# Kernel tuning notes

Hardware: AMD Instinct MI355X
Metric: run time of the kernel (lower is better)

Reference implementation:

```python
import jax
import jax.numpy as jnp
from jax import lax

D_MODEL = 1024
BATCH = 2
SEQ = 8192
DEPTH = 2

GRID_W = 64
CTX_LEN = 256
EPS = 1e-6

LSTM_HEADS = 4
LSTM_DIM = 128
LSTM_WIDTH = LSTM_HEADS * LSTM_DIM
LSTM_CONV = 5
LSTM_CHUNK = 128

ATTN_HEADS = 8
ATTN_KV_HEADS = 2
ATTN_GROUP = ATTN_HEADS // ATTN_KV_HEADS
ATTN_DIM = 64
ATTN_WINDOW = 128
ATTN_BLOCK = 128
ROPE_BASE = 10000.0

AB_SPLITS = (LSTM_WIDTH, LSTM_WIDTH, LSTM_WIDTH, LSTM_WIDTH, 4 * LSTM_HEADS,
             ATTN_HEADS * ATTN_DIM, ATTN_KV_HEADS * ATTN_DIM, ATTN_KV_HEADS * ATTN_DIM)
AB_IN = sum(AB_SPLITS)
AB_OFFSETS = tuple(sum(AB_SPLITS[:i + 1]) for i in range(len(AB_SPLITS) - 1))
AB_MIX = LSTM_WIDTH + ATTN_HEADS * ATTN_DIM

GM_CHUNK = 128
GM_GROUPS = 8
GM_HALF = 2 * D_MODEL

N_EXPERTS = 16
EC_FACTOR = 2
D_EXPERT = D_MODEL


def rmsnorm(x, g):
    xf = x.astype(jnp.float32)
    y = xf * lax.rsqrt(jnp.mean(xf * xf, axis=-1, keepdims=True) + EPS)
    return (y * g.astype(jnp.float32)).astype(x.dtype)


def layernorm(x, g, b):
    xf = x.astype(jnp.float32)
    mu = jnp.mean(xf, axis=-1, keepdims=True)
    var = jnp.mean(jnp.square(xf - mu), axis=-1, keepdims=True)
    return ((xf - mu) * lax.rsqrt(var + EPS) * g.astype(jnp.float32) + b.astype(jnp.float32)).astype(x.dtype)


def adaln(cond, w, b):
    m = jax.nn.silu(cond) @ w + b
    return jnp.split(m[..., None, :], 6, axis=-1)


def modulate(x, g, shift, scale):
    return rmsnorm(x, g) * (1 + scale) + shift


def axial_rope(n, dim):
    rows = n // GRID_W
    row = jnp.repeat(jnp.arange(rows), GRID_W).astype(jnp.float32)
    col = jnp.tile(jnp.arange(GRID_W), rows).astype(jnp.float32)
    nf = dim // 4
    inv = ROPE_BASE ** (-jnp.arange(nf, dtype=jnp.float32) / nf)
    ang = jnp.concatenate([row[:, None] * inv, col[:, None] * inv], axis=-1)
    return jnp.cos(ang), jnp.sin(ang)


def apply_rope(x, cos, sin):
    x1, x2 = jnp.split(x.astype(jnp.float32), 2, axis=-1)
    c = cos[None, :, None, :]
    s = sin[None, :, None, :]
    return jnp.concatenate([x1 * c - x2 * s, x2 * c + x1 * s], axis=-1).astype(x.dtype)


def centred_depthwise_conv(x, w):
    return lax.conv_general_dilated(
        x, w[:, None, :].astype(x.dtype), window_strides=(1,),
        padding=[(LSTM_CONV // 2, LSTM_CONV // 2)],
        dimension_numbers=('NWC', 'WIO', 'NWC'), feature_group_count=x.shape[-1])


def zero_state(batch):
    return (jnp.zeros((batch, LSTM_HEADS, LSTM_DIM, LSTM_DIM), jnp.float32),
            jnp.zeros((batch, LSTM_HEADS, LSTM_DIM), jnp.float32),
            jnp.zeros((batch, LSTM_HEADS), jnp.float32))


def mlstm_state_update(state, k, v, logi, logf):
    cm, nv, m = state
    b = jnp.cumsum(logf, axis=-1)
    g = b[..., -1]
    w = g[..., None] - b + logi
    m_new = jnp.maximum(g + m, jnp.max(w, axis=-1))
    decay = jnp.exp(g + m - m_new)
    wt = jnp.exp(w - m_new[..., None])
    c_new = decay[..., None, None] * cm + jnp.einsum('bhl,bhlv,bhlk->bhvk', wt, v, k)
    n_new = decay[..., None] * nv + jnp.einsum('bhl,bhlk->bhk', wt, k)
    return (c_new, n_new, m_new)


def mlstm_chunk(state, q, k, v, logi, logf):
    cm, nv, m = state
    length = q.shape[-2]
    b = jnp.cumsum(logf, axis=-1)
    order = jnp.tril(jnp.ones((length, length), bool))
    log_d = jnp.where(order, b[..., :, None] - b[..., None, :] + logi[..., None, :], -jnp.inf)
    log_inter = b + m[..., None]
    m_row = jnp.maximum(log_inter, jnp.max(log_d, axis=-1))
    s = jnp.einsum('bhqd,bhkd->bhqk', q, k) * jnp.exp(log_d - m_row[..., None])
    a = jnp.exp(log_inter - m_row)
    num = jnp.einsum('bhqk,bhkv->bhqv', s, v) + a[..., None] * jnp.einsum('bhvk,bhqk->bhqv', cm, q)
    den = jnp.sum(s, axis=-1) + a * jnp.einsum('bhk,bhqk->bhq', nv, q)
    h = num / jnp.maximum(jnp.abs(den), jnp.exp(-m_row))[..., None]
    return mlstm_state_update(state, k, v, logi, logf), h


def mlstm_scan(q, k, v, logi, logf, state0):
    bsz, heads, n, d = q.shape
    nc = n // LSTM_CHUNK

    def to_chunks(t):
        t = t.reshape(t.shape[:2] + (nc, LSTM_CHUNK) + t.shape[3:])
        return jnp.moveaxis(t, 2, 0)

    state, h = lax.scan(lambda st, xs: mlstm_chunk(st, *xs), state0,
                        tuple(to_chunks(t) for t in (q, k, v, logi, logf)))
    return jnp.moveaxis(h, 0, 2).reshape(bsz, heads, n, d), state


def mlstm_inputs(aq, ak, av, ag, conv_w, gate_b):
    bsz, n, _ = aq.shape
    qk = jax.nn.silu(centred_depthwise_conv(jnp.concatenate([aq, ak], axis=-1), conv_w))
    q, k = jnp.split(qk, 2, axis=-1)
    heads = lambda t: t.reshape(bsz, n, LSTM_HEADS, LSTM_DIM).transpose(0, 2, 1, 3).astype(jnp.float32)
    gates = (ag + gate_b).astype(jnp.float32).reshape(bsz, n, 4, LSTM_HEADS).transpose(2, 0, 3, 1)
    fwd = (gates[0], jax.nn.log_sigmoid(gates[1]))
    bwd = (gates[2], jax.nn.log_sigmoid(gates[3]))
    return heads(q), heads(k) * LSTM_DIM ** -0.5, heads(av), fwd, bwd


def mlstm_output(h, o, g):
    bsz, heads, n, d = h.shape
    h = h.transpose(0, 2, 1, 3)
    h = h * lax.rsqrt(jnp.mean(h * h, axis=-1, keepdims=True) + EPS)
    h = h.reshape(bsz, n, heads * d) * g.astype(jnp.float32)
    return (h * jax.nn.sigmoid(o.astype(jnp.float32))).astype(o.dtype)


def window_attn(q, k, v, kc, vc, sink):
    bsz, n = q.shape[0], q.shape[1]
    nb = n // ATTN_BLOCK
    nctx = kc.shape[1]
    qb = q.reshape(bsz, nb, ATTN_BLOCK, ATTN_KV_HEADS, ATTN_GROUP, ATTN_DIM)

    def windows(t):
        tp = jnp.pad(t, ((0, 0), (ATTN_BLOCK, ATTN_BLOCK), (0, 0), (0, 0)))
        tp = tp.reshape(bsz, nb + 2, ATTN_BLOCK, ATTN_KV_HEADS, ATTN_DIM)
        return jnp.concatenate([tp[:, :-2], tp[:, 1:-1], tp[:, 2:]], axis=2)

    kw, vw = windows(k), windows(v)
    qpos = jnp.arange(nb)[:, None] * ATTN_BLOCK + jnp.arange(ATTN_BLOCK)[None]
    kpos = jnp.arange(nb)[:, None] * ATTN_BLOCK - ATTN_BLOCK + jnp.arange(3 * ATTN_BLOCK)[None]
    valid = ((jnp.abs(qpos[:, :, None] - kpos[:, None, :]) <= ATTN_WINDOW)
             & (kpos[:, None, :] >= 0) & (kpos[:, None, :] < n))
    scale = ATTN_DIM ** -0.5
    s_loc = jnp.einsum('bnqgrd,bnkgd->bngrqk', qb, kw).astype(jnp.float32) * scale
    s_loc = jnp.where(valid[None, :, None, None], s_loc, -jnp.inf)
    s_ctx = jnp.einsum('bnqgrd,bcgd->bngrqc', qb, kc).astype(jnp.float32) * scale
    s_sink = jnp.broadcast_to(sink.reshape(ATTN_KV_HEADS, ATTN_GROUP).astype(jnp.float32)[None, None, :, :, None, None],
                              s_loc.shape[:-1] + (1,))
    p = jax.nn.softmax(jnp.concatenate([s_loc, s_ctx, s_sink], axis=-1), axis=-1).astype(v.dtype)
    w3 = 3 * ATTN_BLOCK
    out = (jnp.einsum('bngrqk,bnkgd->bnqgrd', p[..., :w3], vw)
           + jnp.einsum('bngrqc,bcgd->bnqgrd', p[..., w3:w3 + nctx], vc))
    return out.reshape(bsz, n, ATTN_HEADS * ATTN_DIM)


def context_attn(q, k, v, sink):
    bsz, nctx = q.shape[0], q.shape[1]
    qg = q.reshape(bsz, nctx, ATTN_KV_HEADS, ATTN_GROUP, ATTN_DIM)
    s = jnp.einsum('bqgrd,bkgd->bgrqk', qg, k).astype(jnp.float32) * ATTN_DIM ** -0.5
    s_sink = jnp.broadcast_to(sink.reshape(ATTN_KV_HEADS, ATTN_GROUP).astype(jnp.float32)[None, :, :, None, None],
                              s.shape[:-1] + (1,))
    p = jax.nn.softmax(jnp.concatenate([s, s_sink], axis=-1), axis=-1).astype(v.dtype)
    out = jnp.einsum('bgrqk,bkgd->bqgrd', p[..., :nctx], v)
    return out.reshape(bsz, nctx, ATTN_HEADS * ATTN_DIM)


def mixer_ab(hx, hc, ctx_needed, w_in, conv_w, gate_b, head_g, sink, w_out, cos, sin):
    bsz, n, _ = hx.shape
    nctx = hc.shape[1]
    aqx, akx, avx, aox, agx, bqx, bkx, bvx = jnp.split(hx @ w_in, AB_OFFSETS, axis=-1)
    aqc, akc, avc, aoc, agc, bqc, bkc, bvc = jnp.split(hc @ w_in, AB_OFFSETS, axis=-1)
    rev = lambda t: jnp.flip(t, axis=2)

    qx, kx, vx, fx, bx = mlstm_inputs(aqx, akx, avx, agx, conv_w, gate_b)
    qc, kc, vc, fc, bc = mlstm_inputs(aqc, akc, avc, agc, conv_w, gate_b)
    zero = zero_state(bsz)
    if ctx_needed:
        hcf, st_f = mlstm_scan(qc, kc, vc, fc[0], fc[1], zero)
        hcb, st_b = mlstm_scan(rev(qc), rev(kc), rev(vc), rev(bc[0]), rev(bc[1]), zero)
    else:
        st_f = mlstm_state_update(zero, kc, vc, fc[0], fc[1])
        st_b = mlstm_state_update(zero, rev(kc), rev(vc), rev(bc[0]), rev(bc[1]))
    hxf, _ = mlstm_scan(qx, kx, vx, fx[0], fx[1], st_f)
    hxb, _ = mlstm_scan(rev(qx), rev(kx), rev(vx), rev(bx[0]), rev(bx[1]), st_b)
    a_x = mlstm_output(hxf + rev(hxb), aox, head_g)

    q_lat = apply_rope(bqx.reshape(bsz, n, ATTN_HEADS, ATTN_DIM), cos, sin)
    k_lat = apply_rope(bkx.reshape(bsz, n, ATTN_KV_HEADS, ATTN_DIM), cos, sin)
    v_lat = bvx.reshape(bsz, n, ATTN_KV_HEADS, ATTN_DIM)
    k_ctx = bkc.reshape(bsz, nctx, ATTN_KV_HEADS, ATTN_DIM)
    v_ctx = bvc.reshape(bsz, nctx, ATTN_KV_HEADS, ATTN_DIM)
    b_x = window_attn(q_lat, k_lat, v_lat, k_ctx, v_ctx, sink)

    y_x = jnp.concatenate([a_x, b_x], axis=-1) @ w_out
    y_c = None
    if ctx_needed:
        a_c = mlstm_output(hcf + rev(hcb), aoc, head_g)
        b_c = context_attn(bqc.reshape(bsz, nctx, ATTN_HEADS, ATTN_DIM), k_ctx, v_ctx, sink)
        y_c = jnp.concatenate([a_c, b_c], axis=-1) @ w_out
    return y_x, y_c


def mixer_chunk_gmlp(h, w_in, ln_g, ln_b, w_s, b_s, w_out):
    bsz, n, _ = h.shape
    u, v = jnp.split(jax.nn.gelu(h @ w_in), 2, axis=-1)
    v = layernorm(v, ln_g, ln_b).reshape(bsz, n // GM_CHUNK, GM_CHUNK, GM_GROUPS, GM_HALF // GM_GROUPS)
    v = jnp.einsum('gpq,bnqgc->bnpgc', w_s, v) + b_s.T[None, None, :, :, None]
    return (u * v.reshape(bsz, n, GM_HALF)) @ w_out


def ec_moe(h, w_router, w_gate, w_up, w_down):
    n, d = h.shape[1], h.shape[2]
    cap = max(1, EC_FACTOR * n // N_EXPERTS)
    aff = jax.nn.softmax((h @ w_router).astype(jnp.float32), axis=-1)
    gate, idx = lax.top_k(jnp.swapaxes(aff, 1, 2), cap)
    xe = jax.vmap(lambda hb, ib: hb[ib])(h, idx)
    hid = jax.nn.silu(jnp.einsum('becd,edf->becf', xe, w_gate)) * jnp.einsum('becd,edf->becf', xe, w_up)
# ... rest of the reference not shown
```

## Files before the change

### kernel.hip

```cpp
#include <hip/hip_runtime.h>
#include <hip/hip_cooperative_groups.h>
#include <cstdio>
namespace cg = cooperative_groups;

#define DI __device__ __forceinline__
typedef unsigned short bf16_t;
using bf16x8 = __attribute__((ext_vector_type(8))) short;
using s16x4 = __attribute__((ext_vector_type(4))) short;
using f32x16 = __attribute__((ext_vector_type(16))) float;
#define MFMA(a, b, c) __builtin_amdgcn_mfma_f32_32x32x16_bf16((a), (b), (c), 0, 0, 0)

#ifndef COOP
#define COOP 1
#endif

constexpr int DM = 1024, NBAT = 2, SEQ = 8192, NTOK = NBAT * SEQ, CTXL = 256, NROW = NTOK + NBAT * CTXL;
constexpr int PLD = 2816;
constexpr int NSTEP = 66;
constexpr float EPS = 1e-6f;

constexpr size_t al256(size_t x) { return (x + 255) & ~(size_t)255; }
constexpr size_t O_BAR = 0;
constexpr size_t O_WIN = 16384;
constexpr size_t O_WOUT = O_WIN + al256((size_t)PLD * 1024 * 2);
// ... 226 lines not shown
    const int v = (MODE == 1 && row >= NTOK) ? 2 : (row >> 13);
    const float* sh = modv + (layer * 3 + v) * 6144 + (which ? 3 : 0) * 1024;
    const float* sc = sh + 1024;
    float4 xv[4];
    float ss = 0.f;
#pragma unroll
    for (int i = 0; i < 4; ++i) xv[i] = nx[i];
    if (row + rstride < nrows) {
      const float* s1_ = MOD_SRC(row + rstride);
#pragma unroll
      for (int i = 0; i < 4; ++i) nx[i] = *(const float4*)(s1_ + (i * 64 + lane) * 4);
    }
    if (COMB) {
      float4 ca[4];
      moe_combine_row(p, row, lane, ca);
      const float* g2 = modv + ((layer - 1) * 3 + v) * 6144 + 5 * 1024;
#pragma unroll
      for (int i = 0; i < 4; ++i) {
        const float4 gg = *(const float4*)(g2 + (i * 64 + lane) * 4);
        xv[i].x += gg.x * ca[i].x; xv[i].y += gg.y * ca[i].y; xv[i].z += gg.z * ca[i].z; xv[i].w += gg.w * ca[i].w;
        *(float4*)(p.out + (size_t)row * 1024 + (i * 64 + lane) * 4) = xv[i];
      }
    }
#pragma unroll
    for (int i = 0; i < 4; ++i) ss += xv[i].x * xv[i].x + xv[i].y * xv[i].y + xv[i].z * xv[i].z + xv[i].w * xv[i].w;
    ss = wsum(ss);
    const float rstd = rsqrtf(ss * (1.f / 1024.f) + EPS);
    float4 yv[4];
#pragma unroll
    for (int i = 0; i < 4; ++i) {
      const int col = (i * 64 + lane) * 4;
      const float4 g4 = *(const float4*)(gn + col), s4 = *(const float4*)(sh + col), c4 = *(const float4*)(sc + col);
      float4 y;
      y.x = xv[i].x * rstd * g4.x * (1.f + c4.x) + s4.x;
      y.y = xv[i].y * rstd * g4.y * (1.f + c4.y) + s4.y;
      y.z = xv[i].z * rstd * g4.z * (1.f + c4.z) + s4.z;
      y.w = xv[i].w * rstd * g4.w * (1.f + c4.w) + s4.w;
      yv[i] = y;
      uint2 o; o.x = pack2(y.x, y.y); o.y = pack2(y.z, y.w);
      *(uint2*)(HA + (size_t)row * 1024 + col) = o;
    }
    if (MODE != 0) {
      float mine = 0.f;
#pragma unroll 1
      for (int e4 = 0; e4 < 16; e4 += 4) {
        float pe0 = 0.f, pe1 = 0.f, pe2 = 0.f, pe3 = 0.f;
#pragma unroll
        for (int i = 0; i < 4; ++i) {
          const float* wp = wt + e4 * 1024 + (i * 64 + lane) * 4;
          const float4 wa = *(const float4*)(wp), wb = *(const float4*)(wp + 1024), wc = *(const float4*)(wp + 2048), wd = *(const float4*)(wp + 3072);
          pe0 += yv[i].x * wa.x + yv[i].y * wa.y + yv[i].z * wa.z + yv[i].w * wa.w;
          pe1 += yv[i].x * wb.x + yv[i].y * wb.y + yv[i].z * wb.z + yv[i].w * wb.w;
          pe2 += yv[i].x * wc.x + yv[i].y * wc.y + yv[i].z * wc.z + yv[i].w * wc.w;
          pe3 += yv[i].x * wd.x + yv[i].y * wd.y + yv[i].z * wd.z + yv[i].w * wd.w;
        }
#pragma unroll
        for (int o = 32; o > 0; o >>= 1) {
          const float q0 = __shfl_xor(pe0, o), q1 = __shfl_xor(pe1, o), q2 = __shfl_xor(pe2, o), q3 = __shfl_xor(pe3, o);
          pe0 += q0; pe1 += q1; pe2 += q2; pe3 += q3;
        }
        const int el = (lane & 15) - e4;
        mine = el == 0 ? pe0 : (el == 1 ? pe1 : (el == 2 ? pe2 : (el == 3 ? pe3 : mine)));
      }
      const int e = lane & 15;
      if (MODE == 1) {
        float val = mine + p.ab_gate_b[e];
        if (((e >> 2) & 1) == 1) val = logsigf(val);
        if (lane < 16) ((float*)(p.ws + O_GL))[(size_t)row * 16 + lane] = val;
      } else {
        float mx = mine;
#pragma unroll
        for (int o = 8; o > 0; o >>= 1) mx = fmaxf(mx, __shfl_xor(mx, o));
        const float ex = expf(mine - mx);
        float sum = ex;
#pragma unroll
        for (int o = 8; o > 0; o >>= 1) sum += __shfl_xor(sum, o);
        if (lane < 16) ((float*)(p.ws + O_AFF))[((size_t)(row >> 13) * 16 + lane) * 8192 + (row & 8191)] = ex / sum;
        if (lane < 16) ((int*)(p.ws + O_INV))[(size_t)row * 16 + lane] = 0;
      }
    }
  }
}

template <class Epi>
DI void gemm_tile(const bf16_t* (&ap)[4], const bf16_t* (&bp)[4], int K, char* smem, Epi&& epi) {
  bf16_t* sA = (bf16_t*)smem;
  bf16_t* sB = sA + 2 * 128 * 72;
  const int t = tid(), lane = t & 63, w = t >> 6, wm = w >> 1, wn = w & 1, r = lane & 31, hh = lane >> 5;
  const int lrow = t >> 3, lcol = (t & 7) * 8;
  const bf16_t* a0p = ap[0]; const bf16_t* a1p = ap[1]; const bf16_t* a2p = ap[2]; const bf16_t* a3p = ap[3];
  const bf16_t* b0p = bp[0]; const bf16_t* b1p = bp[1]; const bf16_t* b2p = bp[2]; const bf16_t* b3p = bp[3];
  f32x16 acc00 = fzero(), acc01 = fzero(), acc10 = fzero(), acc11 = fzero();
  uint4 ra0 = *(const uint4*)a0p, ra1 = *(const uint4*)a1p, ra2 = *(const uint4*)a2p, ra3 = *(const uint4*)a3p;
  uint4 rb0 = *(const uint4*)b0p, rb1 = *(const uint4*)b1p, rb2 = *(const uint4*)b2p, rb3 = *(const uint4*)b3p;
  const int so = lrow * 72 + lcol;
  *(uint4*)(sA + so) = ra0; *(uint4*)(sA + so + 32 * 72) = ra1; *(uint4*)(sA + so + 64 * 72) = ra2; *(uint4*)(sA + so + 96 * 72) = ra3;
  *(uint4*)(sB + so) = rb0; *(uint4*)(sB + so + 32 * 72) = rb1; *(uint4*)(sB + so + 64 * 72) = rb2; *(uint4*)(sB + so + 96 * 72) = rb3;
  __syncthreads();
  const int KT = K >> 6;
  for (int kt = 0; kt < KT; ++kt) {
    const int cur = kt & 1;
    const int kn = (kt + 1 < KT ? kt + 1 : kt) * 64;
    ra0 = *(const uint4*)(a0p + kn); ra1 = *(const uint4*)(a1p + kn); ra2 = *(const uint4*)(a2p + kn); ra3 = *(const uint4*)(a3p + kn);
    rb0 = *(const uint4*)(b0p + kn); rb1 = *(const uint4*)(b1p + kn); rb2 = *(const uint4*)(b2p + kn); rb3 = *(const uint4*)(b3p + kn);
    __builtin_amdgcn_sched_barrier(0);
    const bf16_t* cA = sA + cur * 128 * 72 + (wm * 64 + r) * 72 + hh * 8;
    const bf16_t* cB = sB + cur * 128 * 72 + (wn * 64 + r) * 72 + hh * 8;
    {
      bf16x8 a0 = *(const bf16x8*)(cA), a1 = *(const bf16x8*)(cA + 32 * 72);
      bf16x8 b0 = *(const bf16x8*)(cB), b1 = *(const bf16x8*)(cB + 32 * 72);
#pragma unroll
      for (int ks = 0; ks < 4; ++ks) {
        bf16x8 na0 = a0, na1 = a1, nb0 = b0, nb1 = b1;
        if (ks < 3) {
          na0 = *(const bf16x8*)(cA + (ks + 1) * 16); na1 = *(const bf16x8*)(cA + 32 * 72 + (ks + 1) * 16);
          nb0 = *(const bf16x8*)(cB + (ks + 1) * 16); nb1 = *(const bf16x8*)(cB + 32 * 72 + (ks + 1) * 16);
        }
        acc00 = MFMA(a0, b0, acc00);
        acc01 = MFMA(a0, b1, acc01);
        acc10 = MFMA(a1, b0, acc10);
        acc11 = MFMA(a1, b1, acc11);
        __builtin_amdgcn_sched_barrier(0);
        a0 = na0; a1 = na1; b0 = nb0; b1 = nb1;
      }
    }
    __builtin_amdgcn_sched_barrier(0);
    {
      bf16_t* nA = sA + (cur ^ 1) * 128 * 72 + so;
      bf16_t* nB = sB + (cur ^ 1) * 128 * 72 + so;
      *(uint4*)(nA) = ra0; *(uint4*)(nA + 32 * 72) = ra1; *(uint4*)(nA + 64 * 72) = ra2; *(uint4*)(nA + 96 * 72) = ra3;
      *(uint4*)(nB) = rb0; *(uint4*)(nB + 32 * 72) = rb1; *(uint4*)(nB + 64 * 72) = rb2; *(uint4*)(nB + 96 * 72) = rb3;
    }
    __syncthreads();
  }
  f32x16 acc[2][2];
  acc[0][0] = acc00; acc[0][1] = acc01; acc[1][0] = acc10; acc[1][1] = acc11;
  epi(acc, wm * 64, wn * 64, r, hh);
}

struct TileWalk {
  int L, Lend, nl;
  DI TileWalk(int T, const char* smem) {
    const volatile unsigned* xw = (const volatile unsigned*)(smem + 73728);
    const int nloc = (int)xw[0], sb = (int)xw[2], rk = (int)xw[3], G = (int)gridDim.x;
    nl = nloc;
    L = (T * sb) / G + rk; Lend = (T * (sb + nloc)) / G;
  }
  DI bool valid() const { return L < Lend; }
  DI void next() { L += nl; }
  DI void get(int SM, int SN, int nsn, int& mt, int& nt) const {
    const int s = L / (SM * SN), wi = L % (SM * SN);
    mt = (s / nsn) * SM + wi / SN; nt = (s % nsn) * SN + wi % SN;
  }
};

template <class MakeEpi>
DI void gemm_dense(const bf16_t* A, const bf16_t* Bt, int M, int N, int K, int SM, int SN, char* smem, MakeEpi&& mk) {
  const int t = tid(), lrow = t >> 3, lcol = (t & 7) * 8;
  const int ntn = N >> 7, ntm = M >> 7;
  for (TileWalk tw(ntn * ntm, smem); tw.valid(); tw.next()) {
    int mt, nt; tw.get(SM, SN, ntn / SN, mt, nt);
    const bf16_t* ap[4]; const bf16_t* bp[4];
#pragma unroll
    for (int i = 0; i < 4; ++i) {
      ap[i] = A + (size_t)(mt * 128 + lrow + 32 * i) * K + lcol;
      bp[i] = Bt + (size_t)(nt * 128 + lrow + 32 * i) * K + lcol;
    }
    gemm_tile(ap, bp, K, smem, mk(mt * 128, nt * 128));
  }
}

DI void phase_prep2(const Params& p, char* smem) {
  bf16_t* T = (bf16_t*)smem;
  const bf16_t* P = (const bf16_t*)(p.ws + O_P);
  bf16_t* Qc = (bf16_t*)(p.ws + O_QC); bf16_t* Kc = (bf16_t*)(p.ws + O_KC);
  bf16_t* KT = (bf16_t*)(p.ws + O_KT); bf16_t* VT = (bf16_t*)(p.ws + O_VT);
  bf16_t* RQ = (bf16_t*)(p.ws + O_RQ); bf16_t* RK = (bf16_t*)(p.ws + O_RK);
  bf16_t* AVTX = (bf16_t*)(p.ws + O_AVTX); bf16_t* AVTC = (bf16_t*)(p.ws + O_AVTC);
  const int t = tid();
  for (int item = blockIdx.x; item < 132 * 6; item += gridDim.x) {
    const int sc = item / 6, part = item % 6;
    const bool isx = sc < 128;
    const int row0 = sc * 128;
    const int seq_lo = isx ? (sc >> 6) * 8192 : NTOK + ((sc - 128) >> 1) * 256;
    const int seq_hi = seq_lo + (isx ? 8192 : 256);
    if (part < 4) {
      const int h = part;
      const int col8 = t & 15, rsub = t >> 4;
      for (int pass = 0; pass < 3; ++pass) {
        if (pass == 2 && !isx) break;
        const int pcol = (pass == 0 ? 512 : (pass == 1 ? 1024 : 0)) + h * 128 + col8 * 8;
        float cw[5][8];
        if (pass != 1) {
#pragma unroll
          for (int j = 0; j < 5; ++j)
#pragma unroll
            for (int e = 0; e < 8; ++e) cw[j][e] = p.ab_conv_w[j * 1024 + (pass == 0 ? 512 : 0) + h * 128 + col8 * 8 + e];
        }
        for (int i = 0; i < 8; ++i) {
          const int rl = rsub + 16 * i, row = row0 + rl;
          uint4 o;
          if (pass == 1) {
            o = *(const uint4*)(P + (size_t)row * PLD + pcol);
          } else {
            float a[8];
#pragma unroll
            for (int e = 0; e < 8; ++e) a[e] = 0.f;
#pragma unroll
            for (int j = 0; j < 5; ++j) {
              const int rr = row + j - 2;
              if (rr >= seq_lo && rr < seq_hi) {
                const bf16x8 v = *(const bf16x8*)(P + (size_t)rr * PLD + pcol);
#pragma unroll
                for (int e = 0; e < 8; ++e) a[e] += cw[j][e] * bf2f((bf16_t)v[e]);
              }
            }
            const float scl = pass == 0 ? 0.08838834764831845f : 1.f;
#pragma unroll
            for (int e = 0; e < 8; ++e) a[e] = siluf(a[e]) * scl;
            o.x = pack2(a[0], a[1]); o.y = pack2(a[2], a[3]); o.z = pack2(a[4], a[5]); o.w = pack2(a[6], a[7]);
            if (isx) *(uint4*)((pass == 0 ? Kc : Qc) + (size_t)row * 512 + h * 128 + col8 * 8) = o;
          }
          if (pass < 2) *(uint4*)(T + rl * 136 + col8 * 8) = o;
        }
        if (pass < 2) {
          __syncthreads();
          bf16_t* dstT = (pass == 0 ? KT : VT) + (size_t)(sc * 4 + h) * 16384;
          const int d = t & 127, shf = t >> 7;
#pragma unroll
          for (int s8 = 0; s8 < 8; ++s8) {
            const bf16_t* q = T + (shf * 64 + s8 * 8) * 136 + d;
            uint4 o;
            o.x = (unsigned)q[0] | ((unsigned)q[136] << 16); o.y = (unsigned)q[2 * 136] | ((unsigned)q[3 * 136] << 16);
            o.z = (unsigned)q[4 * 136] | ((unsigned)q[5 * 136] << 16); o.w = (unsigned)q[6 * 136] | ((unsigned)q[7 * 136] << 16);
            *(uint4*)(dstT + d * 128 + shf * 64 + s8 * 8) = o;
          }
          __syncthreads();
        }
      }
    } else if (part == 4) {
      if (!isx) continue;
      for (int idx = t; idx < 512; idx += 256) {
        const int rl = idx >> 2, dc = idx & 3, row = row0 + rl, pos = row - seq_lo;
        const float rp = (float)(pos >> 6), cp = (float)(pos & 63);
        float cs[8], sn[8];
#pragma unroll
        for (int e = 0; e < 8; ++e) {
          const int a = dc * 8 + e;
          const float inv = powf(10000.f, -(float)(a & 15) / 16.f);
          const float ang = (a < 16 ? rp : cp) * inv;
          cs[e] = cosf(ang); sn[e] = sinf(ang);
// ... 538 lines not shown
    }
#pragma unroll
    for (int e = 0; e < 4; ++e) { red[(cg_ * 128 + qq * 4 + e) * 2] = s[e]; red[(cg_ * 128 + qq * 4 + e) * 2 + 1] = s2[e]; }
    __syncthreads();
    if (t < 128) {
      float a = 0.f, b2 = 0.f;
      for (int g = 0; g < 8; ++g) { a += red[(g * 128 + t) * 2]; b2 += red[(g * 128 + t) * 2 + 1]; }
      PART[((size_t)item * 128 + t) * 2] = a;
      PART[((size_t)item * 128 + t) * 2 + 1] = b2;
    }
    __syncthreads();
  }
}
DI void phase_spatial(const Params& p, char* smem) {
  float* smu = (float*)smem;
  float* srs = smu + 128;
  const bf16_t* GVT = (const bf16_t*)(p.ws + O_GVT); const bf16_t* U = (const bf16_t*)(p.ws + O_U);
  const float* PART = (const float*)(p.ws + O_STATS);
  bf16_t* UV = (bf16_t*)(p.ws + O_UV);
  for (int item = blockIdx.x; item < 1024; item += gridDim.x) {
    int t_ = tid();
    const int t = t_, lane = t & 63, w = t >> 6, r = lane & 31, hh = lane >> 5;
    const int chunk = item >> 3, g = item & 7;
    if (t < 128) {
      float a = 0.f, b2 = 0.f;
#pragma unroll
      for (int j = 0; j < 8; ++j) { a += PART[((size_t)(chunk * 8 + j) * 128 + t) * 2]; b2 += PART[((size_t)(chunk * 8 + j) * 128 + t) * 2 + 1]; }
      const float mu = a * (1.f / 2048.f);
      const float var = fmaxf(b2 * (1.f / 2048.f) - mu * mu, 0.f);
      smu[t] = mu; srs[t] = rsqrtf(var + EPS);
    }
    __syncthreads();
    const float* Ws = p.gm_w_s + (size_t)g * 16384;
    f32x16 acc[2][4];
#pragma unroll
    for (int i = 0; i < 4; ++i) { acc[0][i] = fzero(); acc[1][i] = fzero(); }
    const int cA = g * 256 + w * 64 + r, cB = cA + 32;
    const float lgA = p.gm_ln_g[cA], lbA = p.gm_ln_b[cA], lgB = p.gm_ln_g[cB], lbB = p.gm_ln_b[cB];
    const bf16_t* vA = GVT + ((size_t)chunk * 2048 + cA) * 128 + hh * 8;
    const bf16_t* vB = GVT + ((size_t)chunk * 2048 + cB) * 128 + hh * 8;
    for (int ks = 0; ks < 8; ++ks) {
      const bf16x8 ra = ldfrag(vA + ks * 16), rbv = ldfrag(vB + ks * 16);
      const float* mu = smu + ks * 16 + hh * 8; const float* rs = srs + ks * 16 + hh * 8;
      const bf16x8 aA = pack8((bf2f((bf16_t)ra[0]) - mu[0]) * rs[0] * lgA + lbA, (bf2f((bf16_t)ra[1]) - mu[1]) * rs[1] * lgA + lbA,
                              (bf2f((bf16_t)ra[2]) - mu[2]) * rs[2] * lgA + lbA, (bf2f((bf16_t)ra[3]) - mu[3]) * rs[3] * lgA + lbA,
                              (bf2f((bf16_t)ra[4]) - mu[4]) * rs[4] * lgA + lbA, (bf2f((bf16_t)ra[5]) - mu[5]) * rs[5] * lgA + lbA,
                              (bf2f((bf16_t)ra[6]) - mu[6]) * rs[6] * lgA + lbA, (bf2f((bf16_t)ra[7]) - mu[7]) * rs[7] * lgA + lbA);
      const bf16x8 aB = pack8((bf2f((bf16_t)rbv[0]) - mu[0]) * rs[0] * lgB + lbB, (bf2f((bf16_t)rbv[1]) - mu[1]) * rs[1] * lgB + lbB,
                              (bf2f((bf16_t)rbv[2]) - mu[2]) * rs[2] * lgB + lbB, (bf2f((bf16_t)rbv[3]) - mu[3]) * rs[3] * lgB + lbB,
                              (bf2f((bf16_t)rbv[4]) - mu[4]) * rs[4] * lgB + lbB, (bf2f((bf16_t)rbv[5]) - mu[5]) * rs[5] * lgB + lbB,
                              (bf2f((bf16_t)rbv[6]) - mu[6]) * rs[6] * lgB + lbB, (bf2f((bf16_t)rbv[7]) - mu[7]) * rs[7] * lgB + lbB);
#pragma unroll
      for (int pb = 0; pb < 4; ++pb) {
        const float* wp = Ws + (pb * 32 + r) * 128 + ks * 16 + hh * 8;
        const float4 w0 = *(const float4*)wp, w1 = *(const float4*)(wp + 4);
        const bf16x8 bw = pack8(w0.x, w0.y, w0.z, w0.w, w1.x, w1.y, w1.z, w1.w);
        acc[0][pb] = MFMA(aA, bw, acc[0][pb]);
        acc[1][pb] = MFMA(aB, bw, acc[1][pb]);
      }
    }
#pragma unroll
    for (int pb = 0; pb < 4; ++pb) {
      const int pp = pb * 32 + r;
      const float bs = p.gm_b_s[g * 128 + pp];
      const size_t rowo = ((size_t)chunk * 128 + pp) * 2048 + g * 256 + w * 64 + 4 * hh;
#pragma unroll
      for (int cb = 0; cb < 2; ++cb)
#pragma unroll
        for (int q4 = 0; q4 < 4; ++q4) {
          const size_t o = rowo + cb * 32 + 8 * q4;
          const s16x4 uu = *(const s16x4*)(U + o);
          uint2 st;
          st.x = pack2(bf2f((bf16_t)uu[0]) * (acc[cb][pb][4 * q4] + bs), bf2f((bf16_t)uu[1]) * (acc[cb][pb][4 * q4 + 1] + bs));
          st.y = pack2(bf2f((bf16_t)uu[2]) * (acc[cb][pb][4 * q4 + 2] + bs), bf2f((bf16_t)uu[3]) * (acc[cb][pb][4 * q4 + 3] + bs));
          *(uint2*)(UV + o) = st;
        }
    }
    __syncthreads();
  }
}

struct EpiBf16 {
  bf16_t* dst; int ld;
  DI void operator()(f32x16 (&acc)[2][2], int mb, int nb, int r, int hh) const {
#pragma unroll
    for (int mi = 0; mi < 2; ++mi)
#pragma unroll
      for (int ni = 0; ni < 2; ++ni)
#pragma unroll
        for (int i = 0; i < 16; ++i)
          dst[(size_t)(mb + mi * 32 + crow(i, hh)) * ld + nb + ni * 32 + r] = f2bf(acc[mi][ni][i]);
  }
};
struct EpiRes {
  float* out; const float* base; const float* gate;
  DI void operator()(f32x16 (&acc)[2][2], int mb, int nb, int r, int hh) const {
#pragma unroll
    for (int ni = 0; ni < 2; ++ni) {
      const int n = nb + ni * 32 + r;
      const float gt = gate[n];
#pragma unroll
      for (int mi = 0; mi < 2; ++mi) {
        const size_t o0 = (size_t)(mb + mi * 32 + 4 * hh) * 1024 + n;
        float* op = out + o0; const float* bp = base + o0;
#pragma unroll
        for (int i = 0; i < 16; ++i) {
          const int off = ((i & 3) + 8 * (i >> 2)) * 1024;
          op[off] = bp[off] + gt * acc[mi][ni][i];
        }
        __builtin_amdgcn_sched_barrier(0);
      }
    }
  }
};
struct EpiGelu {
  bf16_t* U; bf16_t* GVT; int m0, n0;
  DI void operator()(f32x16 (&acc)[2][2], int mb, int nb, int r, int hh) const {
    if (n0 < 2048) {
#pragma unroll
      for (int mi = 0; mi < 2; ++mi)
#pragma unroll
        for (int ni = 0; ni < 2; ++ni)
#pragma unroll
          for (int i = 0; i < 16; ++i)
            U[(size_t)(m0 + mb + mi * 32 + crow(i, hh)) * 2048 + n0 + nb + ni * 32 + r] = f2bf(geluf(acc[mi][ni][i]));
    } else {
      const int chunk = m0 >> 7;
#pragma unroll
      for (int mi = 0; mi < 2; ++mi)
#pragma unroll
        for (int ni = 0; ni < 2; ++ni) {
          const int cc = n0 - 2048 + nb + ni * 32 + r;
          bf16_t* d = GVT + ((size_t)chunk * 2048 + cc) * 128 + mb + mi * 32 + 4 * hh;
#pragma unroll
          for (int q4 = 0; q4 < 4; ++q4) {
            uint2 u;
            u.x = pack2(geluf(acc[mi][ni][4 * q4]), geluf(acc[mi][ni][4 * q4 + 1]));
            u.y = pack2(geluf(acc[mi][ni][4 * q4 + 2]), geluf(acc[mi][ni][4 * q4 + 3]));
            *(uint2*)(d + 8 * q4) = u;
          }
        }
    }
  }
};
struct EpiSwiglu {
  bf16_t* hid;
  DI void operator()(f32x16 (&acc)[2][2], int mb, int nb, int r, int hh) const {
    const int f = (nb >> 1) + r;
#pragma unroll
    for (int mi = 0; mi < 2; ++mi)
#pragma unroll
      for (int i = 0; i < 16; ++i) {
        const float gv = acc[mi][0][i], uv = acc[mi][1][i];
        hid[(size_t)(mb + mi * 32 + crow(i, hh)) * 1024 + f] = f2bf(siluf(gv) * uv);
      }
  }
};
struct EpiMoeOut {
  float* out; const int* idx; const float* gate; const float* gt2;
  int n0;
  DI void operator()(f32x16 (&acc)[2][2], int mb, int nb, int r, int hh) const {
#pragma unroll
    for (int mi = 0; mi < 2; ++mi)
#pragma unroll
      for (int i = 0; i < 16; ++i) {
        const int slot = mb + mi * 32 + crow(i, hh);
        const int tok = idx[slot];
        const float gs = gate[slot];
#pragma unroll
        for (int ni = 0; ni < 2; ++ni) {
          const int n = nb + ni * 32 + r;
          unsafeAtomicAdd(out + (size_t)tok * 1024 + n0 + n, gt2[n] * gs * acc[mi][ni][i]);
        }
      }
  }
};

DI void phase_moe1(const Params& p, char* smem) {
  const bf16_t* HA = (const bf16_t*)(p.ws + O_HA); const bf16_t* WGU = (const bf16_t*)(p.ws + O_MGU);
  const int* IDX = (const int*)(p.ws + O_IDX); bf16_t* HID = (bf16_t*)(p.ws + O_HID);
  const int t = tid(), lrow = t >> 3, lcol = (t & 7) * 8;
  for (TileWalk tw(256 * 16, smem); tw.valid(); tw.next()) {
    int mg, nt; tw.get(8, 8, 2, mg, nt);
    const int e = mg >> 4, b = (mg >> 3) & 1, mt = mg & 7, be = b * 16 + e;
    const bf16_t* ap[4]; const bf16_t* bp[4];
#pragma unroll
    for (int i = 0; i < 4; ++i) {
      const int tok = IDX[be * 1024 + mt * 128 + lrow + 32 * i];
      ap[i] = HA + ((size_t)b * 8192 + tok) * 1024 + lcol;
      bp[i] = WGU + ((size_t)e * 2048 + nt * 128 + lrow + 32 * i) * 1024 + lcol;
    }
    gemm_tile(ap, bp, 1024, smem, EpiSwiglu{HID + ((size_t)be * 1024 + mt * 128) * 1024 + nt * 64});
  }
}
DI void phase_moe2(const Params& p, int layer, char* smem) {
  const bf16_t* HID = (const bf16_t*)(p.ws + O_HID); const bf16_t* WD = (const bf16_t*)(p.ws + O_MD);
  const int* IDX = (const int*)(p.ws + O_IDX); const float* GATE = (const float*)(p.ws + O_GATE);
  const float* modv = (const float*)(p.ws + O_MODV);
  const int t = tid(), lrow = t >> 3, lcol = (t & 7) * 8;
  for (TileWalk tw(256 * 8, smem); tw.valid(); tw.next()) {
    int mg, nt; tw.get(8, 8, 1, mg, nt);
    const int e = mg >> 4, b = (mg >> 3) & 1, mt = mg & 7, be = b * 16 + e;
    const bf16_t* ap[4]; const bf16_t* bp[4];
#pragma unroll
    for (int i = 0; i < 4; ++i) {
      ap[i] = HID + ((size_t)be * 1024 + mt * 128 + lrow + 32 * i) * 1024 + lcol;
      bp[i] = WD + ((size_t)e * 1024 + nt * 128 + lrow + 32 * i) * 1024 + lcol;
    }
    gemm_tile(ap, bp, 1024, smem, EpiBf16{(bf16_t*)(p.ws + O_YE) + ((size_t)be * 1024 + mt * 128) * 1024 + nt * 128, 1024});
  }
}

DI void phase_final(const Params& p) {
  const int t = tid(), lane = t & 63, w = t >> 6;
  for (int row = blockIdx.x * 4 + w; row < NTOK; row += gridDim.x * 4) {
    float* src = p.out + (size_t)row * 1024;
    float4 xv[4]; float ss = 0.f;
#pragma unroll
    for (int i = 0; i < 4; ++i) xv[i] = *(const float4*)(src + (i * 64 + lane) * 4);
    {
      float4 ca[4];
      moe_combine_row(p, row, lane, ca);
      const float* g2 = (const float*)(p.ws + O_MODV) + (1 * 3 + (row >> 13)) * 6144 + 5 * 1024;
#pragma unroll
      for (int i = 0; i < 4; ++i) {
        const float4 gg = *(const float4*)(g2 + (i * 64 + lane) * 4);
        xv[i].x += gg.x * ca[i].x; xv[i].y += gg.y * ca[i].y; xv[i].z += gg.z * ca[i].z; xv[i].w += gg.w * ca[i].w;
      }
    }
#pragma unroll
    for (int i = 0; i < 4; ++i) ss += xv[i].x * xv[i].x + xv[i].y * xv[i].y + xv[i].z * xv[i].z + xv[i].w * xv[i].w;
    ss = wsum(ss);
    const float rstd = rsqrtf(ss * (1.f / 1024.f) + EPS);
#pragma unroll
    for (int i = 0; i < 4; ++i) {
      const int col = (i * 64 + lane) * 4;
      const float4 g4 = *(const float4*)(p.final_norm_g + col);
      float4 y; y.x = xv[i].x * rstd * g4.x; y.y = xv[i].y * rstd * g4.y; y.z = xv[i].z * rstd * g4.z; y.w = xv[i].w * rstd * g4.w;
      *(float4*)(src + col) = y;
    }
  }
}

constexpr int NPHASE = 22;
DI void run_phase(const Params& p, int ph, char* smem) {
  const float* modv = (const float*)(p.ws + O_MODV);
  switch (ph) {
#if !defined(ONLY) || ONLY == 0
    case 0:
      phase_adaln(p, smem);
      __syncthreads();
      tconv(p.ab_w_in, 2832, 2832, 1024, 1, 0, (bf16_t*)(p.ws + O_WIN), 0, 1, smem);
      tconv(p.ab_w_out, 1024, 1024, 1024, 1, 0, (bf16_t*)(p.ws + O_WOUT), 0, 0, smem);
      tconv(p.gm_w_in, 4096, 4096, 1024, 1, 0, (bf16_t*)(p.ws + O_GMIN), 0, 0, smem);
      tconv(p.gm_w_out, 1024, 1024, 2048, 1, 0, (bf16_t*)(p.ws + O_GMOUT), 0, 0, smem);
      tconv_moe(p, 0, smem);
      break;
#endif
#if !defined(ONLY) || ONLY == 1
    case 1: phase_modulate<1, false>(p, 0, 0, smem); break;
#endif
#if !defined(ONLY) || ONLY == 2
    case 2:
      gemm_dense((const bf16_t*)(p.ws + O_HA), (const bf16_t*)(p.ws + O_WIN), NROW, PLD, 1024, 6, 11, smem,
                 [&](int m0, int n0) { return EpiBf16{(bf16_t*)(p.ws + O_P) + (size_t)m0 * PLD + n0, PLD}; });
      break;
#endif
#if !defined(ONLY) || ONLY == 3
    case 3: phase_prep2(p, smem); break;
#endif
#if !defined(ONLY) || ONLY == 4
    case 4:
      for (int item = blockIdx.x; item < 1024 + 8 * NSTEP; item += gridDim.x) {
        if (item < 1024) attn_item(p, item); else mlstm_local_item(p, item - 1024, smem);
      }
      break;
#endif
#if !defined(ONLY) || ONLY == 5
    case 5: phase_scan(p, smem); break;
#endif
#if !defined(ONLY) || ONLY == 6
    case 6:
      for (int item = blockIdx.x; item < 512; item += gridDim.x) mlstm_out_item(p, item, smem);
      break;
#endif
#if !defined(ONLY) || ONLY == 7
    case 7:
      gemm_dense((const bf16_t*)(p.ws + O_HA), (const bf16_t*)(p.ws + O_WOUT), NTOK, 1024, 1024, 8, 8, smem,
                 [&](int m0, int n0) {
                   return EpiRes{p.out + (size_t)m0 * 1024 + n0, p.x + (size_t)m0 * 1024 + n0, modv + (0 * 3 + (m0 >> 13)) * 6144 + 2 * 1024 + n0};
                 });
      break;
// ... 216 lines not shown
```

Baseline: 2.161 ms.

## Enlarge GEMM tiles to 256x128 with single-buffered LDS and offset addressing

```diff
diff --git a/kernel.hip b/kernel.hip
--- a/kernel.hip
+++ b/kernel.hip
@@ -332,67 +332,64 @@
   }
 }
 
-template <class Epi>
-DI void gemm_tile(const bf16_t* (&ap)[4], const bf16_t* (&bp)[4], int K, char* smem, Epi&& epi) {
+template <bool DENSEA, class Epi>
+DI void gemm_tile(const bf16_t* Abase, const unsigned (&aoff)[8], const bf16_t* Bbase, unsigned boff, int K, char* smem, Epi&& epi) {
   bf16_t* sA = (bf16_t*)smem;
-  bf16_t* sB = sA + 2 * 128 * 72;
+  bf16_t* sB = sA + 256 * 72;
   const int t = tid(), lane = t & 63, w = t >> 6, wm = w >> 1, wn = w & 1, r = lane & 31, hh = lane >> 5;
   const int lrow = t >> 3, lcol = (t & 7) * 8;
-  const bf16_t* a0p = ap[0]; const bf16_t* a1p = ap[1]; const bf16_t* a2p = ap[2]; const bf16_t* a3p = ap[3];
-  const bf16_t* b0p = bp[0]; const bf16_t* b1p = bp[1]; const bf16_t* b2p = bp[2]; const bf16_t* b3p = bp[3];
-  f32x16 acc00 = fzero(), acc01 = fzero(), acc10 = fzero(), acc11 = fzero();
-  uint4 ra0 = *(const uint4*)a0p, ra1 = *(const uint4*)a1p, ra2 = *(const uint4*)a2p, ra3 = *(const uint4*)a3p;
-  uint4 rb0 = *(const uint4*)b0p, rb1 = *(const uint4*)b1p, rb2 = *(const uint4*)b2p, rb3 = *(const uint4*)b3p;
+  const unsigned bst = 32u * (unsigned)K;
+  f32x16 acc[4][2];
+#pragma unroll
+  for (int i = 0; i < 4; ++i) { acc[i][0] = fzero(); acc[i][1] = fzero(); }
+  uint4 A0, A1, A2, A3, A4, A5, A6, A7, B0, B1, B2, B3;
+#define GLOADT(kn_) { \
+    const bf16_t* Ak_ = Abase + (kn_); const bf16_t* Bk_ = Bbase + (kn_);     \
+    if (DENSEA) { \
+      A0 = *(const uint4*)(Ak_ + aoff[0]); A1 = *(const uint4*)((Ak_ + bst) + aoff[0]); A2 = *(const uint4*)((Ak_ + 2 * bst) + aoff[0]); A3 = *(const uint4*)((Ak_ + 3 * bst) + aoff[0]); \
+      A4 = *(const uint4*)((Ak_ + 4 * bst) + aoff[0]); A5 = *(const uint4*)((Ak_ + 5 * bst) + aoff[0]); A6 = *(const uint4*)((Ak_ + 6 * bst) + aoff[0]); A7 = *(const uint4*)((Ak_ + 7 * bst) + aoff[0]); \
+    } else { \
+      A0 = *(const uint4*)(Ak_ + aoff[0]); A1 = *(const uint4*)(Ak_ + aoff[1]); A2 = *(const uint4*)(Ak_ + aoff[2]); A3 = *(const uint4*)(Ak_ + aoff[3]); \
+      A4 = *(const uint4*)(Ak_ + aoff[4]); A5 = *(const uint4*)(Ak_ + aoff[5]); A6 = *(const uint4*)(Ak_ + aoff[6]); A7 = *(const uint4*)(Ak_ + aoff[7]); \
+    } \
+    B0 = *(const uint4*)(Bk_ + boff); B1 = *(const uint4*)((Bk_ + bst) + boff); B2 = *(const uint4*)((Bk_ + 2 * bst) + boff); B3 = *(const uint4*)((Bk_ + 3 * bst) + boff); }
+  GLOADT(0)
   const int so = lrow * 72 + lcol;
-  *(uint4*)(sA + so) = ra0; *(uint4*)(sA + so + 32 * 72) = ra1; *(uint4*)(sA + so + 64 * 72) = ra2; *(uint4*)(sA + so + 96 * 72) = ra3;
-  *(uint4*)(sB + so) = rb0; *(uint4*)(sB + so + 32 * 72) = rb1; *(uint4*)(sB + so + 64 * 72) = rb2; *(uint4*)(sB + so + 96 * 72) = rb3;
-  __syncthreads();
+  const bf16_t* cA = sA + (wm * 128 + r) * 72 + hh * 8;
+  const bf16_t* cB = sB + (wn * 64 + r) * 72 + hh * 8;
   const int KT = K >> 6;
   for (int kt = 0; kt < KT; ++kt) {
-    const int cur = kt & 1;
-    const int kn = (kt + 1 < KT ? kt + 1 : kt) * 64;
-    ra0 = *(const uint4*)(a0p + kn); ra1 = *(const uint4*)(a1p + kn); ra2 = *(const uint4*)(a2p + kn); ra3 = *(const uint4*)(a3p + kn);
-    rb0 = *(const uint4*)(b0p + kn); rb1 = *(const uint4*)(b1p + kn); rb2 = *(const uint4*)(b2p + kn); rb3 = *(const uint4*)(b3p + kn);
+    __syncthreads();
+    *(uint4*)(sA + so) = A0; *(uint4*)(sA + so + 32 * 72) = A1; *(uint4*)(sA + so + 64 * 72) = A2; *(uint4*)(sA + so + 96 * 72) = A3;
+    *(uint4*)(sA + so + 128 * 72) = A4; *(uint4*)(sA + so + 160 * 72) = A5; *(uint4*)(sA + so + 192 * 72) = A6; *(uint4*)(sA + so + 224 * 72) = A7;
+    *(uint4*)(sB + so) = B0; *(uint4*)(sB + so + 32 * 72) = B1; *(uint4*)(sB + so + 64 * 72) = B2; *(uint4*)(sB + so + 96 * 72) = B3;
+    __syncthreads();
+    { const int kn = (kt + 1 < KT ? kt + 1 : kt) * 64; GLOADT(kn) }
     __builtin_amdgcn_sched_barrier(0);
-    const bf16_t* cA = sA + cur * 128 * 72 + (wm * 64 + r) * 72 + hh * 8;
-    const bf16_t* cB = sB + cur * 128 * 72 + (wn * 64 + r) * 72 + hh * 8;
-    {
-      bf16x8 a0 = *(const bf16x8*)(cA), a1 = *(const bf16x8*)(cA + 32 * 72);
-      bf16x8 b0 = *(const bf16x8*)(cB), b1 = *(const bf16x8*)(cB + 32 * 72);
-#pragma unroll
-      for (int ks = 0; ks < 4; ++ks) {
-        bf16x8 na0 = a0, na1 = a1, nb0 = b0, nb1 = b1;
-        if (ks < 3) {
-          na0 = *(const bf16x8*)(cA + (ks + 1) * 16); na1 = *(const bf16x8*)(cA + 32 * 72 + (ks + 1) * 16);
-          nb0 = *(const bf16x8*)(cB + (ks + 1) * 16); nb1 = *(const bf16x8*)(cB + 32 * 72 + (ks + 1) * 16);
-        }
-        acc00 = MFMA(a0, b0, acc00);
-        acc01 = MFMA(a0, b1, acc01);
-        acc10 = MFMA(a1, b0, acc10);
-        acc11 = MFMA(a1, b1, acc11);
-        __builtin_amdgcn_sched_barrier(0);
-        a0 = na0; a1 = na1; b0 = nb0; b1 = nb1;
-      }
+#pragma unroll
+    for (int ks = 0; ks < 4; ++ks) {
+      const bf16x8 b0 = *(const bf16x8*)(cB + ks * 16), b1 = *(const bf16x8*)(cB + 32 * 72 + ks * 16);
+#pragma unroll
+      for (int mi = 0; mi < 4; ++mi) {
+        const bf16x8 a = *(const bf16x8*)(cA + mi * 32 * 72 + ks * 16);
+        acc[mi][0] = MFMA(a, b0, acc[mi][0]);
+        acc[mi][1] = MFMA(a, b1, acc[mi][1]);
+      }
+      if (ks == 1) __builtin_amdgcn_sched_barrier(0);
     }
     __builtin_amdgcn_sched_barrier(0);
-    {
-      bf16_t* nA = sA + (cur ^ 1) * 128 * 72 + so;
-      bf16_t* nB = sB + (cur ^ 1) * 128 * 72 + so;
-      *(uint4*)(nA) = ra0; *(uint4*)(nA + 32 * 72) = ra1; *(uint4*)(nA + 64 * 72) = ra2; *(uint4*)(nA + 96 * 72) = ra3;
-      *(uint4*)(nB) = rb0; *(uint4*)(nB + 32 * 72) = rb1; *(uint4*)(nB + 64 * 72) = rb2; *(uint4*)(nB + 96 * 72) = rb3;
-    }
-    __syncthreads();
-  }
-  f32x16 acc[2][2];
-  acc[0][0] = acc00; acc[0][1] = acc01; acc[1][0] = acc10; acc[1][1] = acc11;
-  epi(acc, wm * 64, wn * 64, r, hh);
+  }
+#undef GLOADT
+  epi(acc, wm * 128, wn * 64, r, hh);
 }
 
 struct TileWalk {
   int L, Lend, nl;
   DI TileWalk(int T, const char* smem) {
     const volatile unsigned* xw = (const volatile unsigned*)(smem + 73728);
-    const int nloc = (int)xw[0], sb = (int)xw[2], rk = (int)xw[3], G = (int)gridDim.x;
+    const int nloc = (int)xw[0], sb = (int)xw[2], rk = (int)xw[3];
+    int G = (int)gridDim.x;
+    asm volatile("" : "+s"(G));
     nl = nloc;
     L = (T * sb) / G + rk; Lend = (T * (sb + nloc)) / G;
   }
@@ -407,16 +404,13 @@
 template <class MakeEpi>
 DI void gemm_dense(const bf16_t* A, const bf16_t* Bt, int M, int N, int K, int SM, int SN, char* smem, MakeEpi&& mk) {
   const int t = tid(), lrow = t >> 3, lcol = (t & 7) * 8;
-  const int ntn = N >> 7, ntm = M >> 7;
+  const int ntn = N >> 7, ntm = M >> 8;
   for (TileWalk tw(ntn * ntm, smem); tw.valid(); tw.next()) {
     int mt, nt; tw.get(SM, SN, ntn / SN, mt, nt);
-    const bf16_t* ap[4]; const bf16_t* bp[4];
-#pragma unroll
-    for (int i = 0; i < 4; ++i) {
-      ap[i] = A + (size_t)(mt * 128 + lrow + 32 * i) * K + lcol;
-      bp[i] = Bt + (size_t)(nt * 128 + lrow + 32 * i) * K + lcol;
-    }
-    gemm_tile(ap, bp, K, smem, mk(mt * 128, nt * 128));
+    unsigned aoff[8];
+#pragma unroll
+    for (int i = 0; i < 8; ++i) aoff[i] = (unsigned)(lrow + 32 * i) * (unsigned)K + (unsigned)lcol;
+    gemm_tile<true>(A + (size_t)mt * 256 * K, aoff, Bt + (size_t)(nt * 128) * K, (unsigned)lrow * (unsigned)K + (unsigned)lcol, K, smem, mk(mt * 256, nt * 128));
   }
 }
 
@@ -1121,9 +1115,9 @@
 
 struct EpiBf16 {
   bf16_t* dst; int ld;
-  DI void operator()(f32x16 (&acc)[2][2], int mb, int nb, int r, int hh) const {
-#pragma unroll
-    for (int mi = 0; mi < 2; ++mi)
+  DI void operator()(f32x16 (&acc)[4][2], int mb, int nb, int r, int hh) const {
+#pragma unroll
+    for (int mi = 0; mi < 4; ++mi)
 #pragma unroll
       for (int ni = 0; ni < 2; ++ni)
 #pragma unroll
@@ -1133,44 +1127,47 @@
 };
 struct EpiRes {
   float* out; const float* base; const float* gate;
-  DI void operator()(f32x16 (&acc)[2][2], int mb, int nb, int r, int hh) const {
+  DI void operator()(f32x16 (&acc)[4][2], int mb, int nb, int r, int hh) const {
 #pragma unroll
     for (int ni = 0; ni < 2; ++ni) {
       const int n = nb + ni * 32 + r;
       const float gt = gate[n];
 #pragma unroll
-      for (int mi = 0; mi < 2; ++mi) {
-        const size_t o0 = (size_t)(mb + mi * 32 + 4 * hh) * 1024 + n;
-        float* op = out + o0; const float* bp = base + o0;
-#pragma unroll
-        for (int i = 0; i < 16; ++i) {
-          const int off = ((i & 3) + 8 * (i >> 2)) * 1024;
-          op[off] = bp[off] + gt * acc[mi][ni][i];
+      for (int mi = 0; mi < 4; ++mi) {
+        const unsigned o0 = (unsigned)(mb + mi * 32 + 4 * hh) * 1024u + (unsigned)n;
+#pragma unroll
+        for (int q4 = 0; q4 < 4; ++q4) {
+          const float b0 = base[o0 + (8 * q4 + 0) * 1024], b1 = base[o0 + (8 * q4 + 1) * 1024], b2 = base[o0 + (8 * q4 + 2) * 1024], b3 = base[o0 + (8 * q4 + 3) * 1024];
+          out[o0 + (8 * q4 + 0) * 1024] = b0 + gt * acc[mi][ni][4 * q4];
+          out[o0 + (8 * q4 + 1) * 1024] = b1 + gt * acc[mi][ni][4 * q4 + 1];
+          out[o0 + (8 * q4 + 2) * 1024] = b2 + gt * acc[mi][ni][4 * q4 + 2];
+          out[o0 + (8 * q4 + 3) * 1024] = b3 + gt * acc[mi][ni][4 * q4 + 3];
+          __builtin_amdgcn_sched_barrier(0);
         }
-        __builtin_amdgcn_sched_barrier(0);
       }
     }
   }
 };
 struct EpiGelu {
   bf16_t* U; bf16_t* GVT; int m0, n0;
-  DI void operator()(f32x16 (&acc)[2][2], int mb, int nb, int r, int hh) const {
+  DI void operator()(f32x16 (&acc)[4][2], int mb, int nb, int r, int hh) const {
     if (n0 < 2048) {
 #pragma unroll
-      for (int mi = 0; mi < 2; ++mi)
+      for (int mi = 0; mi < 4; ++mi)
 #pragma unroll
         for (int ni = 0; ni < 2; ++ni)
 #pragma unroll
           for (int i = 0; i < 16; ++i)
             U[(size_t)(m0 + mb + mi * 32 + crow(i, hh)) * 2048 + n0 + nb + ni * 32 + r] = f2bf(geluf(acc[mi][ni][i]));
     } else {
-      const int chunk = m0 >> 7;
-#pragma unroll
-      for (int mi = 0; mi < 2; ++mi)
+#pragma unroll
+      for (int mi = 0; mi < 4; ++mi) {
+        const int mrow = m0 + mb + mi * 32;
+        const int chunk = mrow >> 7, q0 = mrow & 127;
 #pragma unroll
         for (int ni = 0; ni < 2; ++ni) {
           const int cc = n0 - 2048 + nb + ni * 32 + r;
-          bf16_t* d = GVT + ((size_t)chunk * 2048 + cc) * 128 + mb + mi * 32 + 4 * hh;
+          bf16_t* d = GVT + ((size_t)chunk * 2048 + cc) * 128 + q0 + 4 * hh;
 #pragma unroll
           for (int q4 = 0; q4 < 4; ++q4) {
             uint2 u;
@@ -1179,15 +1176,16 @@
             *(uint2*)(d + 8 * q4) = u;
           }
         }
+      }
     }
   }
 };
 struct EpiSwiglu {
   bf16_t* hid;
-  DI void operator()(f32x16 (&acc)[2][2], int mb, int nb, int r, int hh) const {
+  DI void operator()(f32x16 (&acc)[4][2], int mb, int nb, int r, int hh) const {
     const int f = (nb >> 1) + r;
 #pragma unroll
-    for (int mi = 0; mi < 2; ++mi)
+    for (int mi = 0; mi < 4; ++mi)
 #pragma unroll
       for (int i = 0; i < 16; ++i) {
         const float gv = acc[mi][0][i], uv = acc[mi][1][i];
@@ -1195,58 +1193,31 @@
       }
   }
 };
-struct EpiMoeOut {
-  float* out; const int* idx; const float* gate; const float* gt2;
-  int n0;
-  DI void operator()(f32x16 (&acc)[2][2], int mb, int nb, int r, int hh) const {
-#pragma unroll
-    for (int mi = 0; mi < 2; ++mi)
-#pragma unroll
-      for (int i = 0; i < 16; ++i) {
-        const int slot = mb + mi * 32 + crow(i, hh);
-        const int tok = idx[slot];
-        const float gs = gate[slot];
-#pragma unroll
-        for (int ni = 0; ni < 2; ++ni) {
-          const int n = nb + ni * 32 + r;
-          unsafeAtomicAdd(out + (size_t)tok * 1024 + n0 + n, gt2[n] * gs * acc[mi][ni][i]);
-        }
-      }
-  }
-};
-
 DI void phase_moe1(const Params& p, char* smem) {
   const bf16_t* HA = (const bf16_t*)(p.ws + O_HA); const bf16_t* WGU = (const bf16_t*)(p.ws + O_MGU);
   const int* IDX = (const int*)(p.ws + O_IDX); bf16_t* HID = (bf16_t*)(p.ws + O_HID);
   const int t = tid(), lrow = t >> 3, lcol = (t & 7) * 8;
-  for (TileWalk tw(256 * 16, smem); tw.valid(); tw.next()) {
+  for (TileWalk tw(128 * 16, smem); tw.valid(); tw.next()) {
     int mg, nt; tw.get(8, 8, 2, mg, nt);
-    const int e = mg >> 4, b = (mg >> 3) & 1, mt = mg & 7, be = b * 16 + e;
-    const bf16_t* ap[4]; const bf16_t* bp[4];
-#pragma unroll
-    for (int i = 0; i < 4; ++i) {
-      const int tok = IDX[be * 1024 + mt * 128 + lrow + 32 * i];
-      ap[i] = HA + ((size_t)b * 8192 + tok) * 1024 + lcol;
-      bp[i] = WGU + ((size_t)e * 2048 + nt * 128 + lrow + 32 * i) * 1024 + lcol;
-    }
-    gemm_tile(ap, bp, 1024, smem, EpiSwiglu{HID + ((size_t)be * 1024 + mt * 128) * 1024 + nt * 64});
+    const int e = mg >> 3, b = (mg >> 2) & 1, mt = mg & 3, be = b * 16 + e;
+    unsigned aoff[8];
+#pragma unroll
+    for (int i = 0; i < 8; ++i) aoff[i] = (unsigned)IDX[be * 1024 + mt * 256 + lrow + 32 * i] * 1024u + (unsigned)lcol;
+    gemm_tile<false>(HA + (size_t)b * 8192 * 1024, aoff, WGU + ((size_t)e * 2048 + nt * 128) * 1024, (unsigned)lrow * 1024u + (unsigned)lcol, 1024, smem,
+              EpiSwiglu{HID + ((size_t)be * 1024 + mt * 256) * 1024 + nt * 64});
   }
 }
 DI void phase_moe2(const Params& p, int layer, char* smem) {
   const bf16_t* HID = (const bf16_t*)(p.ws + O_HID); const bf16_t* WD = (const bf16_t*)(p.ws + O_MD);
-  const int* IDX = (const int*)(p.ws + O_IDX); const float* GATE = (const float*)(p.ws + O_GATE);
-  const float* modv = (const float*)(p.ws + O_MODV);
   const int t = tid(), lrow = t >> 3, lcol = (t & 7) * 8;
-  for (TileWalk tw(256 * 8, smem); tw.valid(); tw.next()) {
+  for (TileWalk tw(128 * 8, smem); tw.valid(); tw.next()) {
     int mg, nt; tw.get(8, 8, 1, mg, nt);
-    const int e = mg >> 4, b = (mg >> 3) & 1, mt = mg & 7, be = b * 16 + e;
-    const bf16_t* ap[4]; const bf16_t* bp[4];
-#pragma unroll
-    for (int i = 0; i < 4; ++i) {
-      ap[i] = HID + ((size_t)be * 1024 + mt * 128 + lrow + 32 * i) * 1024 + lcol;
-      bp[i] = WD + ((size_t)e * 1024 + nt * 128 + lrow + 32 * i) * 1024 + lcol;
-    }
-    gemm_tile(ap, bp, 1024, smem, EpiBf16{(bf16_t*)(p.ws + O_YE) + ((size_t)be * 1024 + mt * 128) * 1024 + nt * 128, 1024});
+    const int e = mg >> 3, b = (mg >> 2) & 1, mt = mg & 3, be = b * 16 + e;
+    unsigned aoff[8];
+#pragma unroll
+    for (int i = 0; i < 8; ++i) aoff[i] = (unsigned)(lrow + 32 * i) * 1024u + (unsigned)lcol;
+    gemm_tile<true>(HID + ((size_t)be * 1024 + mt * 256) * 1024, aoff, WD + ((size_t)e * 1024 + nt * 128) * 1024, (unsigned)lrow * 1024u + (unsigned)lcol, 1024, smem,
+              EpiBf16{(bf16_t*)(p.ws + O_YE) + ((size_t)be * 1024 + mt * 256) * 1024 + nt * 128, 1024});
   }
 }
 
```

Result: faster. 2.076 ms (-3.9%).
